# Performance work log

Measured on AMD Instinct MI355X. Metric: run time of the kernel, lower is better.

Reference implementation:

```python
import math
import jax
import jax.numpy as jnp
from jax import lax

D_MODEL = 2048
BATCH = 2
SEQ = 4096
DEPTH = 4

N_MIXERS = 2
N_CONV_LAYERS = (DEPTH + 1) // 2
N_NSA_LAYERS = DEPTH // 2
CONV_WIDTH = 3
NSA_HEADS = 16
NSA_HEAD_DIM = 128
NSA_KV_GROUPS = 4
NSA_HPG = NSA_HEADS // NSA_KV_GROUPS
NSA_Q_COLS = NSA_HEADS * NSA_HEAD_DIM
NSA_KV_COLS = NSA_KV_GROUPS * NSA_HEAD_DIM
NSA_N_KV = 6
NSA_GATE_COLS = 3 * NSA_HEADS
NSA_IN_COLS = NSA_Q_COLS + NSA_N_KV * NSA_KV_COLS + NSA_GATE_COLS
CMP_BLOCK = 32
CMP_STRIDE = 16
CMP_HIDDEN = 256
SEL_BLOCK = 64
SEL_TOPK = 16
WINDOW = 512
Q_BLOCK = 128
FORCE_SCORE = 1e4
NEG_INF = -1e30
REL_BUCKETS = 32
REL_MAX_DIST = 128
PEER_HEADS = 8
PEER_NKEYS = 128
PEER_EXPERTS = PEER_NKEYS ** 2
PEER_DKEY = 256
PEER_TOPK = 16
PEER_CHUNK = 128
NORM_EPS = 1e-6


def rmsnorm(x, g):
    xf = x.astype(jnp.float32)
    y = xf * lax.rsqrt(jnp.mean(xf * xf, axis=-1, keepdims=True) + NORM_EPS)
    return (y * g.astype(jnp.float32)).astype(x.dtype)


def masked_softmax(logits, valid):
    z = jnp.where(valid, logits.astype(jnp.float32), NEG_INF)
    return jax.nn.softmax(z, axis=-1) * valid


def t5_bucket(dist):
    n = jnp.maximum(dist, 0)
    max_exact = REL_BUCKETS // 2
    nf = jnp.maximum(n, 1).astype(jnp.float32)
    large = max_exact + (jnp.log(nf / max_exact) / math.log(REL_MAX_DIST / max_exact)
                         * (REL_BUCKETS - max_exact)).astype(jnp.int32)
    large = jnp.minimum(large, REL_BUCKETS - 1)
    return jnp.where(n < max_exact, n, large)


def shortconv_mixer(h, w_in, conv_k, w_out):
    D = h.shape[-1]
    b_gate, c_gate, u = jnp.split(h @ w_in, 3, axis=-1)
    z = c_gate * u
    zc = lax.conv_general_dilated(z, conv_k[:, None, :], window_strides=(1,),
                                  padding=[(CONV_WIDTH - 1, 0)],
                                  dimension_numbers=('NWC', 'WIO', 'NWC'),
                                  feature_group_count=D)
    return (b_gate * zc) @ w_out


def compress_blocks(tok, blk_idx, pos, w1, w2):
    B, G, _, dh = tok.shape
    blocks = tok[:, :, blk_idx] + pos
    flat = blocks.reshape(B, G, blk_idx.shape[0], CMP_BLOCK * dh)
    return jax.nn.gelu(flat @ w1) @ w2


def nsa_mixer(h, w_in, cmp_pos_k, cmp_pos_v, cmp_w1_k, cmp_w2_k, cmp_w1_v, cmp_w2_v, w_out, rel_bias):
    B, S, _ = h.shape
    G, R, dh = NSA_KV_GROUPS, NSA_HPG, NSA_HEAD_DIM
    n_c = (S - CMP_BLOCK) // CMP_STRIDE + 1
    n_sel = S // SEL_BLOCK
    k_top = min(SEL_TOPK, n_sel)
    nq = S // Q_BLOCK
    scale = dh ** -0.5

    proj = h @ w_in
    q = proj[..., :NSA_Q_COLS].reshape(B, S, G, R, dh).transpose(0, 2, 3, 1, 4)
    kv = proj[..., NSA_Q_COLS:NSA_Q_COLS + NSA_N_KV * NSA_KV_COLS]
    kv = kv.reshape(B, S, NSA_N_KV, G, dh).transpose(2, 0, 3, 1, 4)
    k_cmp_tok, v_cmp_tok, k_sel, v_sel, k_win, v_win = kv[0], kv[1], kv[2], kv[3], kv[4], kv[5]
    gate_logits = proj[..., NSA_Q_COLS + NSA_N_KV * NSA_KV_COLS:].astype(jnp.float32)
    gates = jax.nn.sigmoid(gate_logits).reshape(B, S, 3, G, R).transpose(2, 0, 3, 4, 1)[..., None]

    blk_idx = jnp.arange(n_c)[:, None] * CMP_STRIDE + jnp.arange(CMP_BLOCK)[None]
    k_c = compress_blocks(k_cmp_tok, blk_idx, cmp_pos_k, cmp_w1_k, cmp_w2_k)
    v_c = compress_blocks(v_cmp_tok, blk_idx, cmp_pos_v, cmp_w1_v, cmp_w2_v)
    c_start = jnp.arange(n_c) * CMP_STRIDE
    c_end = c_start + CMP_BLOCK - 1
    j_sel = jnp.arange(n_sel)
    overlap = ((c_start[:, None] < (j_sel[None] + 1) * SEL_BLOCK)
               & (j_sel[None] * SEL_BLOCK <= c_end[:, None])).astype(jnp.float32)

    k_blocks = k_sel.reshape(B, G, n_sel, SEL_BLOCK, dh)
    v_blocks = v_sel.reshape(B, G, n_sel, SEL_BLOCK, dh)
    kw_pad = jnp.pad(k_win, ((0, 0), (0, 0), (WINDOW, 0), (0, 0)))
    vw_pad = jnp.pad(v_win, ((0, 0), (0, 0), (WINDOW, 0), (0, 0)))
    b_ix = jnp.arange(B)[:, None, None, None]
    g_ix = jnp.arange(G)[None, :, None, None]
    rb_heads = rel_bias.reshape(REL_BUCKETS, G, R)

    def head_bias(dist):
        return jnp.moveaxis(rb_heads[t5_bucket(dist)], (2, 3), (0, 1))

    def block(args):
        q_blk, i = args
        t = i * Q_BLOCK + jnp.arange(Q_BLOCK)
        dist_c = t[:, None] - c_end[None]
        lc = jnp.einsum('bgrqd,bgcd->bgrqc', q_blk, k_c) * scale + head_bias(dist_c)
        p_c = masked_softmax(lc, dist_c >= 0)
        o_c = jnp.einsum('bgrqc,bgcd->bgrqd', p_c.astype(v_c.dtype), v_c)
        imp = jnp.einsum('bgrqc,cj->bgqj', p_c, overlap)
        cur = t // SEL_BLOCK
        forced = (j_sel[None] == 0) | (j_sel[None] == cur[:, None]) | (j_sel[None] == cur[:, None] - 1)
        causal_j = j_sel[None] * SEL_BLOCK <= t[:, None]
        score = jnp.where(forced, FORCE_SCORE, jnp.where(causal_j, imp, -1.0))
        _, sel = lax.top_k(score, k_top)
        kg = k_blocks[b_ix, g_ix, sel]
        vg = v_blocks[b_ix, g_ix, sel]
        pos_s = sel[..., None] * SEL_BLOCK + jnp.arange(SEL_BLOCK)
        dist_s = t[:, None, None] - pos_s
        bias_s = jnp.moveaxis(rb_heads[t5_bucket(dist_s), g_ix[..., None]], -1, 2)
        ls = jnp.einsum('bgrqd,bgqkld->bgrqkl', q_blk, kg) * scale + bias_s
        p_s = masked_softmax(ls.reshape(B, G, R, Q_BLOCK, k_top * SEL_BLOCK),
                             (dist_s >= 0).reshape(B, G, 1, Q_BLOCK, k_top * SEL_BLOCK))
        p_s = p_s.reshape(B, G, R, Q_BLOCK, k_top, SEL_BLOCK)
        o_s = jnp.einsum('bgrqkl,bgqkld->bgrqd', p_s.astype(vg.dtype), vg)
        kw = lax.dynamic_slice_in_dim(kw_pad, i * Q_BLOCK, Q_BLOCK + WINDOW, axis=2)
        vw = lax.dynamic_slice_in_dim(vw_pad, i * Q_BLOCK, Q_BLOCK + WINDOW, axis=2)
        pos_w = i * Q_BLOCK - WINDOW + jnp.arange(Q_BLOCK + WINDOW)
        dist_w = t[:, None] - pos_w[None]
        valid_w = (dist_w >= 0) & (dist_w < WINDOW) & (pos_w[None] >= 0)
        lw = jnp.einsum('bgrqd,bgkd->bgrqk', q_blk, kw) * scale + head_bias(dist_w)
        p_w = masked_softmax(lw, valid_w)
        o_w = jnp.einsum('bgrqk,bgkd->bgrqd', p_w.astype(vw.dtype), vw)
        return o_c, o_s, o_w

    q_blocks = jnp.moveaxis(q.reshape(B, G, R, nq, Q_BLOCK, dh), 3, 0)
    o_c, o_s, o_w = lax.map(block, (q_blocks, jnp.arange(nq)))

    def unblock(o):
        return jnp.moveaxis(o, 0, 3).reshape(B, G, R, S, dh)

    o = gates[0] * unblock(o_c) + gates[1] * unblock(o_s) + gates[2] * unblock(o_w)
    o = o.transpose(0, 3, 1, 2, 4).reshape(B, S, NSA_Q_COLS).astype(h.dtype)
    return o @ w_out


def peer_ffn(h, w_q, sub_keys, u_emb, v_emb):
    B, S, D = h.shape
    T = B * S
    xt = h.reshape(T, D)
    q = (xt @ w_q).reshape(T, PEER_HEADS, 2, PEER_DKEY // 2)
    s = jnp.einsum('thpd,hpnd->thpn', q, sub_keys).astype(jnp.float32)
    s1, i1 = lax.top_k(s[:, :, 0], PEER_TOPK)
    s2, i2 = lax.top_k(s[:, :, 1], PEER_TOPK)
    cand = (s1[..., :, None] + s2[..., None, :]).reshape(T, PEER_HEADS, PEER_TOPK * PEER_TOPK)
    cand_idx = (i1[..., :, None] * PEER_NKEYS + i2[..., None, :]).reshape(T, PEER_HEADS, PEER_TOPK * PEER_TOPK)
    top_s, top_pos = lax.top_k(cand, PEER_TOPK)
    idx = jnp.take_along_axis(cand_idx, top_pos, axis=-1).reshape(T, PEER_HEADS * PEER_TOPK)
    gate = jax.nn.softmax(top_s, axis=-1).reshape(T, PEER_HEADS * PEER_TOPK).astype(h.dtype)
    n_chunk = T // PEER_CHUNK

    def chunk(args):
        x_c, idx_c, g_c = args
        act = jax.nn.gelu(jnp.einsum('ckd,cd->ck', u_emb[idx_c], x_c))
        return jnp.einsum('ck,ckd->cd', g_c * act, v_emb[idx_c])

    out = lax.map(chunk, (xt.reshape(n_chunk, PEER_CHUNK, D),
                          idx.reshape(n_chunk, PEER_CHUNK, -1),
                          gate.reshape(n_chunk, PEER_CHUNK, -1)))
    return out.reshape(B, S, D)


def setup_inputs(seed: int = 0) -> dict:
    key = jax.random.key(seed)
    ks = jax.random.split(key, 22)
    D = D_MODEL
    dh = NSA_HEAD_DIM

    def nrm(k, shape, scale):
        return jax.random.normal(k, shape, jnp.float32) * scale

    return {
        'x': nrm(ks[0], (BATCH, SEQ, D), 1.0),
        'rel_bias': nrm(ks[1], (REL_BUCKETS, NSA_HEADS), 0.5),
        'mix_norm': 1.0 + nrm(ks[2], (DEPTH, D), 0.01),
        'ffn_norm': 1.0 + nrm(ks[3], (DEPTH, D), 0.01),
        'final_norm': 1.0 + nrm(ks[4], (D,), 0.01),
        'conv_w_in': nrm(ks[5], (N_CONV_LAYERS, D, 3 * D), D ** -0.5),
        'conv_kernel': nrm(ks[6], (N_CONV_LAYERS, CONV_WIDTH, D), CONV_WIDTH ** -0.5),
        'conv_w_out': nrm(ks[7], (N_CONV_LAYERS, D, D), D ** -0.5),
        'nsa_w_in': nrm(ks[8], (N_NSA_LAYERS, D, NSA_IN_COLS), D ** -0.5),
        'nsa_cmp_pos_k': nrm(ks[9], (N_NSA_LAYERS, CMP_BLOCK, dh), 0.02),
        'nsa_cmp_pos_v': nrm(ks[10], (N_NSA_LAYERS, CMP_BLOCK, dh), 0.02),
        'nsa_cmp_w1_k': nrm(ks[11], (N_NSA_LAYERS, CMP_BLOCK * dh, CMP_HIDDEN), (CMP_BLOCK * dh) ** -0.5),
        'nsa_cmp_w2_k': nrm(ks[12], (N_NSA_LAYERS, CMP_HIDDEN, dh), CMP_HIDDEN ** -0.5),
# ... rest of the reference not shown
```

## Files before the change

### kernel.hip

```cpp
#include <hip/hip_runtime.h>
#include <cstdio>
#include <cstdint>

#ifndef MK_N_LAUNCHES
#define MK_N_LAUNCHES 1
#endif

#ifndef PROBE_MASK
#define PROBE_MASK 0
#endif
#ifndef PROBE_TSKIP
#define PROBE_TSKIP 0
#endif
#define PROBE_U ((PROBE_MASK >> 14) & 1)
#define PROBE_V ((PROBE_MASK >> 15) & 1)
#define PROBE_UF ((PROBE_MASK >> 16) & 1)
#define PROBE_VF ((PROBE_MASK >> 17) & 1)
#define PROBE_UC ((PROBE_MASK >> 18) & 1)
#define LAS __attribute__((address_space(3)))
#define GAS __attribute__((address_space(1)))
typedef unsigned short bf16_t;
typedef short bf16x8 __attribute__((ext_vector_type(8)));
typedef short s16x4 __attribute__((ext_vector_type(4)));
typedef short v4i16_t __attribute__((ext_vector_type(4)));
typedef float f32x2 __attribute__((ext_vector_type(2)));
typedef _Float16 h16x2 __attribute__((ext_vector_type(2)));
typedef float f32x4 __attribute__((ext_vector_type(4)));
// ... 122 lines not shown
                if (u.pn < 8) {
#pragma unroll
                    for (int bj = 0; bj < 2; ++bj) { const f32x4 v0 = acc[ai][bj][m][0] * r, v1 = acc[ai][bj][m][1] * r;
                        u32x4 w; w.x = cvtpk(v0[0], v0[1]); w.y = cvtpk(v0[2], v0[3]); w.z = cvtpk(v1[0], v1[1]); w.w = cvtpk(v1[2], v1[3]);
                        *(u32x4*)(Bg + grow * DM + u.pn * 256 + bj * HALF + wc * 32 + 8 * fq) = w; }
                } else {
                    const float r2 = r * r;
                    const f32x4 v0 = acc[ai][0][m][0] * acc[ai][1][m][0] * r2, v1 = acc[ai][0][m][1] * acc[ai][1][m][1] * r2;
                    u32x4 w; w.x = cvtpk(v0[0], v0[1]); w.y = cvtpk(v0[2], v0[3]); w.z = cvtpk(v1[0], v1[1]); w.w = cvtpk(v1[2], v1[3]);
                    *(u32x4*)(Z + grow * DM + (u.pn - 8) * 128 + wc * 32 + 8 * fq) = w;
                }
            }
    }
};
struct EpiResid {
    static constexpr bool PERM = false;
    const float* base; float* H; bf16_t* Hb; float* ssq;
    __device__ __forceinline__ void operator()(const Acc& acc, const Unit& u, int wr, int wc, int fr, int fq) const {
#pragma unroll
        for (int ai = 0; ai < 2; ++ai)
#pragma unroll
            for (int m = 0; m < 4; ++m) {
                const int lr = ai * HALF + wr * 64 + m * 16 + fr; const size_t grow = (size_t)u.pm * BM + lr; const size_t off = grow * DM + u.pn * 256 + wc * 32 + 4 * fq;
                float s = 0.f;
#pragma unroll
                for (int bj = 0; bj < 2; ++bj)
#pragma unroll
                    for (int n = 0; n < 2; ++n) { const f32x4 b = *(const f32x4*)(base + off + bj * HALF + n * 16); const f32x4 o = b + acc[ai][bj][m][n];
                        *(f32x4*)(H + off + bj * HALF + n * 16) = o; s += (o[0] * o[0] + o[1] * o[1]) + (o[2] * o[2] + o[3] * o[3]);
                        u32x2 w; w.x = cvtpk(o[0], o[1]); w.y = cvtpk(o[2], o[3]); *(u32x2*)(Hb + off + bj * HALF + n * 16) = w; }
                s += __shfl_xor(s, 16); s += __shfl_xor(s, 32);
                if (fq == 0) ssq[grow * 32 + u.pn * 4 + wc] = s;
            }
    }
};
struct EpiNsaIn {
    static constexpr bool PERM = true;
    bf16_t* Q; bf16_t* KV; float* gates; const LAS float* rs;
    __device__ __forceinline__ void operator()(const Acc& acc, const Unit& u, int wr, int wc, int fr, int fq) const {
#pragma unroll
        for (int ai = 0; ai < 2; ++ai)
#pragma unroll
            for (int m = 0; m < 4; ++m) {
                const int lr = ai * HALF + wr * 64 + m * 16 + fr; const float r = rs[u.ord * 256 + lr]; const size_t grow = (size_t)u.pm * BM + lr;
                if (u.pn < 8) {
// ... 798 lines not shown
}
#undef SEC_BEGIN
}


__device__ __forceinline__ void xcd_align(unsigned* cnt, unsigned nloc, int wave, int lane) {
    asm volatile("" ::: "memory"); __builtin_amdgcn_s_barrier(); asm volatile("" ::: "memory");
    if (wave == 0) {
        if (lane == 0) { (void)__hip_atomic_fetch_add(cnt, 1u, RLX_AGENT); }
        unsigned sp = 0u;
        while ((unsigned)__builtin_amdgcn_readfirstlane((int)__hip_atomic_load(cnt, RLX_AGENT)) < nloc) { __builtin_amdgcn_s_sleep(1); if (++sp > 40000u) break; }
    }
    asm volatile("" ::: "memory"); __builtin_amdgcn_s_barrier(); asm volatile("" ::: "memory");
}
namespace peer {
constexpr int LISTS = 0, IDXO = 90112, GATEO = 106496, SUO = 122880;
constexpr int XQO = 0, KEYO = 65536, HISTO = 81920, SXO = 86016;
static_assert(SUO + 16384 <= RING_BYTES && SXO + 256 + 2048 <= IDXO, "PEER tail LDS map");
__device__ __forceinline__ unsigned ford(float f) { const unsigned u = __float_as_uint(f); return (u & 0x80000000u) ? ~u : (u | 0x80000000u); }
__device__ __forceinline__ float finv(unsigned k) { return __uint_as_float((k & 0x80000000u) ? (k & 0x7fffffffu) : ~k); }
#define INS16(L, x) do { unsigned _x = (x); _Pragma("unroll") for (int _s = 0; _s < 16; ++_s) { const unsigned _h = L[_s] > _x ? L[_s] : _x; _x = L[_s] > _x ? _x : L[_s]; L[_s] = _h; } } while (0)

template <int TSKIP> __device__ __forceinline__ void tail_phase(const Frame& F, const Args& a, int layer, const bf16_t* SC, const float* H, const float* ssq, float* Ho, bf16_t* Hb, float* ssqo, float* outp, const unsigned char* Ub, const unsigned char* Vb, const float* Usc, const float* Vsc, unsigned* align_cnt, unsigned nloc) {
    LAS unsigned char* lds = F.lds; const int w = F.wave;
    LAS float* sc = (LAS float*)lds; LAS unsigned* lists = (LAS unsigned*)(lds + LISTS); LAS int* idxs = (LAS int*)(lds + IDXO); LAS float* gts = (LAS float*)(lds + GATEO); LAS float* sus = (LAS float*)(lds + SUO);
    const float* gain = a.ffn_norm + (size_t)layer * DM;
    for (int tile = blockIdx.x; tile < T / 32; tile += F.G) {
        const int t0 = tile * 32;
        int lane = F.lane; asm volatile("" : "+v"(lane)); const int tid = w * 64 + lane;
        unsigned L[16];
#pragma unroll
        for (int s = 0; s < 16; ++s) L[s] = 0u;
#define TK_CE(a_, b_) do { const unsigned h_ = (a_) > (b_) ? (a_) : (b_); (b_) = (a_) > (b_) ? (b_) : (a_); (a_) = h_; } while (0)
#define TK_SCAN() do { _Pragma("unroll") for (int g = 0; g < ((TSKIP & 4) ? 0 : 8); ++g) { unsigned K_[16]; \
            _Pragma("unroll") for (int i = 0; i < 8; ++i) { const unsigned dw = scw[tid * 65 + 8 * g + i]; \
                K_[2 * i] = (ford(bf_lo(dw)) & ~0x7Fu) | (unsigned)(127 - (16 * g + 2 * i)); K_[2 * i + 1] = (ford(bf_hi(dw)) & ~0x7Fu) | (unsigned)(127 - (16 * g + 2 * i + 1)); } \
            SORT_NET \
            _Pragma("unroll") for (int i = 0; i < 16; ++i) L[i] = L[i] > K_[15 - i] ? L[i] : K_[15 - i]; \
// ... 4 lines not shown
            LAS unsigned* scw = (LAS unsigned*)lds;
            u32x4 scv[16];
#pragma unroll
            for (int k = 0; k < 16; ++k) { const int f = tid + 512 * k, tok = f >> 8, hp = (f >> 4) & 15, q = f & 15; scv[k] = *(const u32x4*)(SC + (size_t)(t0 + tok) * DM + hp * 128 + 8 * q); }
            __syncthreads();
#pragma unroll
            for (int k = 0; k < 16; ++k) { const int f = tid + 512 * k, tok = f >> 8, hp = (f >> 4) & 15, q = f & 15; LAS unsigned* d = scw + (tok * 16 + hp) * 65 + 4 * q; d[0] = scv[k][0]; d[1] = scv[k][1]; d[2] = scv[k][2]; d[3] = scv[k][3]; }
            __syncthreads();
            TK_SCAN();
        }
#undef SORT_NET
#undef BITONIC_NET
#undef TK_CE
#undef TK_SCAN
        __syncthreads();
#pragma unroll
        for (int s = 0; s < 16; ++s) lists[tid * 17 + s] = L[s];
        __syncthreads();
        if (tid < 256 && !(TSKIP & 16)) {
            const int tok = tid >> 3, h = tid & 7; const int ta = (tok * 16 + h * 2) * 17, tb = ta + 17;
            float s1[16], s2[16];
#pragma unroll
            for (int s = 0; s < 16; ++s) { s1[s] = finv(lists[ta + s] & ~0x7Fu); s2[s] = finv(lists[tb + s] & ~0x7Fu); }
            unsigned C[16];
#pragma unroll
            for (int s = 0; s < 16; ++s) C[s] = 0u;
#pragma unroll
            for (int x = 0; x < 16; ++x)
#pragma unroll
                for (int y = 0; y < 16; ++y) if ((x + 1) * (y + 1) <= 16) { const unsigned key = (ford(s1[x] + s2[y]) & ~0xFFu) | (unsigned)(255 - (x * 16 + y)); INS16(C, key); }
            float ts[16]; float sum = 0.f; const float mx = finv(C[0] & ~0xFFu);
#pragma unroll
            for (int s = 0; s < 16; ++s) { ts[s] = __builtin_amdgcn_exp2f((finv(C[s] & ~0xFFu) - mx) * LOG2E); sum += ts[s]; }
            const float inv = 1.0f / sum;
#pragma unroll
            for (int s = 0; s < 16; ++s) { const int pos = 255 - (int)(C[s] & 0xFFu), x = pos >> 4, y = pos & 15;
                const int i1 = 127 - (int)(lists[ta + x] & 0x7Fu), i2 = 127 - (int)(lists[tb + y] & 0x7Fu);
                const int e = i1 * 128 + i2; idxs[tok * 128 + h * 16 + s] = e; gts[tok * 128 + h * 16 + s] = ts[s] * inv * Vsc[e] * 256.0f; sus[tok * 128 + h * 16 + s] = Usc[e]; }
        }
        __syncthreads();
        LAS unsigned char* xql = lds + XQO; LAS float* sxl = (LAS float*)(lds + SXO); LAS unsigned* keys = (LAS unsigned*)(lds + KEYO); LAS unsigned* hist = (LAS unsigned*)(lds + HISTO);
        f32x4 hpre[4][8]; float ppre[4];
#pragma unroll
        for (int it4 = 0; it4 < 4; ++it4) { const size_t t = (size_t)t0 + w + 8 * it4;
#pragma unroll
            for (int m = 0; m < 8; ++m) hpre[it4][m] = *(const f32x4*)(H + t * DM + 256 * m + 4 * lane);
            ppre[it4] = lane < 32 ? ssq[t * 32 + lane] : 0.f; }
        f32x4 gpre[8];
#pragma unroll
        for (int m = 0; m < 8; ++m) gpre[m] = *(const f32x4*)(gain + 256 * m + 4 * lane);
#pragma unroll
        for (int it4 = 0; it4 < ((TSKIP & 8) ? 0 : 4); ++it4) {
            const int tl = w + 8 * it4;
            int ln = lane; asm volatile("" : "+v"(ln));
            float pss = ppre[it4]; pss = wave_sum(pss);
            const float rstd = rsqrtf(pss * (1.0f / DM) + EPS);
            {
                float xv[2][16]; float am = 0.f;
#pragma unroll
                for (int j = 0; j < 2; ++j)
#pragma unroll
                    for (int i = 0; i < 4; ++i) { const f32x4 h4 = hpre[it4][i + 4 * j], g4 = gpre[i + 4 * j];
#pragma unroll
                        for (int c = 0; c < 4; ++c) { xv[j][4 * i + c] = h4[c] * rstd * g4[c]; am = __builtin_fmaxf(am, __builtin_fabsf(xv[j][4 * i + c])); } }
                am = __builtin_fmaxf(am, dpp_f<0xB1>(am)); am = __builtin_fmaxf(am, dpp_f<0x4E>(am)); am = __builtin_fmaxf(am, dpp_f<0x141>(am)); am = __builtin_fmaxf(am, dpp_f<0x140>(am));
                am = __builtin_fmaxf(__builtin_fmaxf(__builtin_bit_cast(float, __builtin_amdgcn_readlane(__builtin_bit_cast(int, am), 0)), __builtin_bit_cast(float, __builtin_amdgcn_readlane(__builtin_bit_cast(int, am), 16))),
                                     __builtin_fmaxf(__builtin_bit_cast(float, __builtin_amdgcn_readlane(__builtin_bit_cast(int, am), 32)), __builtin_bit_cast(float, __builtin_amdgcn_readlane(__builtin_bit_cast(int, am), 48))));
                const float qs = am > 0.f ? 119.0f / am : 1.0f;
                if (ln == 0) sxl[tl] = am > 0.f ? am * (1.0f / 119.0f) : 1.0f;
                float sx = 0.f; u32x4 ph, pl;
#pragma unroll
                for (int i = 0; i < 4; ++i) { unsigned wh = 0u, wl = 0u;
#pragma unroll
                    for (int c = 0; c < 4; ++c) { const int x0 = (int)__builtin_rintf(xv[0][4 * i + c] * qs), x1 = (int)__builtin_rintf(xv[1][4 * i + c] * qs); sx += (float)(x0 + x1);
                        const int l0 = ((x0 + 8) & 15) - 8, l1 = ((x1 + 8) & 15) - 8, h0 = (x0 - l0) >> 4, h1 = (x1 - l1) >> 4;
                        wh |= (((unsigned)h0 & 15u) | (((unsigned)h1 & 15u) << 4)) << (8 * c); wl |= (((unsigned)l0 & 15u) | (((unsigned)l1 & 15u) << 4)) << (8 * c); }
                    ph[i] = wh; pl[i] = wl; }
                *(LAS u32x4*)(xql + tl * 2048 + 16 * ln) = ph; *(LAS u32x4*)(xql + tl * 2048 + 1024 + 16 * ln) = pl;
                sx = wave_sum(sx);
                if (ln == 0) sxl[32 + tl] = 0.5f * sx;
            }
        }
        { int td = tid; asm volatile("" : "+v"(td)); hist[td] = 0u; }
        __syncthreads();
        {
            int td = tid; asm volatile("" : "+v"(td));
            unsigned mykey[8];
#pragma unroll
            for (int q = 0; q < 8; ++q) { const int pid = td + 512 * q; const unsigned e = (unsigned)idxs[pid]; mykey[q] = (e << 12) | (unsigned)pid; (void)__hip_atomic_fetch_add(hist + (e >> 6), 1u, __ATOMIC_RELAXED, __HIP_MEMORY_SCOPE_WORKGROUP); }
            __syncthreads();
            if (w == 0) {
                int lane_s = lane; asm volatile("" : "+v"(lane_s));
                unsigned c[4]; unsigned s4 = 0u;
#pragma unroll
                for (int k = 0; k < 4; ++k) { c[k] = hist[4 * lane_s + k]; s4 += c[k]; }
                unsigned inc = s4;
#pragma unroll
// ... 35 lines not shown
                if (align_cnt && (b & 15) == 0) xcd_align(align_cnt + (b >> 3) * 64, nloc, w, lane);
                CO_LOAD(B, kB, kvB); CO_KEYS(kvB, b + 3); __builtin_amdgcn_sched_barrier(0);
                CO_COMP(A, kA);
                CO_LOAD(A, kA, kvA); CO_KEYS(kvA, (b + 4) & 63); __builtin_amdgcn_sched_barrier(0);
                CO_COMP(B, kB);
            }
            CO_LOAD(B, kB, kvB); __builtin_amdgcn_sched_barrier(0);
            CO_COMP(A, kA); __builtin_amdgcn_sched_barrier(0);
            CO_COMP(B, kB);
            }
#undef CO_KEYS
#undef CO_LOAD
#undef CO_COMP
        }
        __syncthreads();
        LAS unsigned* keysv = (LAS unsigned*)(lds + XQO);
        if (!(TSKIP & 32)) for (int s4 = 0; s4 < 4; ++s4) {
            int ln = lane; asm volatile("" : "+v"(ln));
            unsigned kq[2]; int pos[2];
#pragma unroll
            for (int q = 0; q < 2; ++q) { const int pid = (w + 8 * s4) * 128 + ln + 64 * q; kq[q] = ((unsigned)idxs[pid] << 12) | (unsigned)pid; pos[q] = 0; }
            int prefix = 0;
            for (int k = 0; k < 16; ++k) {
                int base = prefix;
#pragma unroll
                for (int q = 0; q < 2; ++q) { const bool hit = (int)(kq[q] >> 22) == k; const unsigned long long m = __ballot(hit);
                    const int r = (int)__builtin_amdgcn_mbcnt_hi((unsigned)(m >> 32), __builtin_amdgcn_mbcnt_lo((unsigned)m, 0u)); pos[q] = hit ? base + r : pos[q]; base += __popcll(m); }
                prefix = base;
            }
#pragma unroll
            for (int q = 0; q < 2; ++q) keysv[512 * w + 128 * s4 + pos[q]] = kq[q];
        }
        LDS_WAIT(); asm volatile("" ::: "memory");
        for (int pr = 0; pr < 2; ++pr) {
            int ln = lane; asm volatile("" : "+v"(ln));
            h16x2 out[2][16];
#pragma unroll
            for (int sl = 0; sl < 2; ++sl)
#pragma unroll
                for (int i = 0; i < 16; ++i) out[sl][i] = (h16x2){(_Float16)0.f, (_Float16)0.f};
            const LAS unsigned* ka = keysv + 512 * w + 256 * pr;
            f32x4 hres[2][8];
#pragma unroll
            for (int sl = 0; sl < 2; ++sl)
#pragma unroll
                for (int m = 0; m < 8; ++m) hres[sl][m] = *(const f32x4*)(H + ((size_t)t0 + w + 8 * (2 * pr + sl)) * DM + 256 * m + 4 * ln);
#define PV_KEYS(kv, b_) do { kv[0] = *(const LAS u32x4*)(ka + (b_) * 4); kv[1] = *(const LAS u32x4*)(ka + 128 + (b_) * 4); } while (0)
#define PV_LOAD(buf, wv, kv) do { _Pragma("unroll") for (int rr = 0; rr < 8; ++rr) { const unsigned key = (unsigned)__builtin_amdgcn_readfirstlane((int)kv[rr >> 2][rr & 3]); \
        buf[rr] = *(const u32x4*)(Vb + (size_t)((PROBE_VF && rep_ == 0) ? (key >> 24) : (key >> 12)) * EROW + 16 * ln); wv[rr] = sus[key & 4095u]; } } while (0)
#define PEER_ACC(buf_, sl_, wgt_) do { const _Float16 wh_ = (_Float16)(wgt_); const h16x2 w2 = (h16x2){wh_, wh_}; _Pragma("unroll") for (int i = 0; i < 4; ++i) { \
        out[sl_][4 * i + 0] = __builtin_elementwise_fma(w2, __builtin_bit_cast(h16x2, __builtin_amdgcn_cvt_scalef32_pk_f16_fp4(buf_[i], 1.0f, 0)), out[sl_][4 * i + 0]); out[sl_][4 * i + 1] = __builtin_elementwise_fma(w2, __builtin_bit_cast(h16x2, __builtin_amdgcn_cvt_scalef32_pk_f16_fp4(buf_[i], 1.0f, 1)), out[sl_][4 * i + 1]); \
        out[sl_][4 * i + 2] = __builtin_elementwise_fma(w2, __builtin_bit_cast(h16x2, __builtin_amdgcn_cvt_scalef32_pk_f16_fp4(buf_[i], 1.0f, 2)), out[sl_][4 * i + 2]); out[sl_][4 * i + 3] = __builtin_elementwise_fma(w2, __builtin_bit_cast(h16x2, __builtin_amdgcn_cvt_scalef32_pk_f16_fp4(buf_[i], 1.0f, 3)), out[sl_][4 * i + 3]); } } while (0)
#define PV_COMP(buf, wv) do { _Pragma("unroll") for (int rr = 0; rr < 8; ++rr) { if (rr < 4) PEER_ACC(buf[rr], 0, wv[rr]); else PEER_ACC(buf[rr], 1, wv[rr]); \
            if (rr < 7) asm volatile("" : "+v"(buf[rr + 1 < 8 ? rr + 1 : 7])); } } while (0)
            if (!(TSKIP & 2)) for (int rep_ = 0; rep_ < (PROBE_V ? 2 : 1); ++rep_) {
                if (PROBE_V && rep_ == 1) {
#pragma unroll
                    for (int sl = 0; sl < 2; ++sl)
#pragma unroll
                        for (int i = 0; i < 16; ++i) { asm volatile("" :: "v"(out[sl][i])); out[sl][i] = (h16x2){(_Float16)0.f, (_Float16)0.f}; }
                }
                u32x4 A[8], B[8], kvA[2], kvB[2]; float wA[8], wB[8];
                PV_KEYS(kvA, 0); PV_KEYS(kvB, 1);
                PV_LOAD(A, wA, kvA); PV_KEYS(kvA, 2);
                for (int b = 0; b < 30; b += 2) {
                    if (align_cnt && (b & 15) == 0) xcd_align(align_cnt + (8 + pr * 4 + (b >> 3)) * 64, nloc, w, lane);
                    PV_LOAD(B, wB, kvB); PV_KEYS(kvB, b + 3); __builtin_amdgcn_sched_barrier(0);
                    PV_COMP(A, wA);
                    PV_LOAD(A, wA, kvA); PV_KEYS(kvA, (b + 4) & 31); __builtin_amdgcn_sched_barrier(0);
                    PV_COMP(B, wB);
                }
                PV_LOAD(B, wB, kvB); __builtin_amdgcn_sched_barrier(0);
                PV_COMP(A, wA); __builtin_amdgcn_sched_barrier(0);
                PV_COMP(B, wB);
            }
#undef PV_KEYS
#undef PV_LOAD
#undef PEER_ACC
#undef PV_COMP
#pragma unroll
            for (int sl = 0; sl < 2; ++sl) {
                const size_t t = (size_t)t0 + w + 8 * (2 * pr + sl);
                float s2 = 0.f; float of[2][16];
#pragma unroll
                for (int j = 0; j < 2; ++j)
#pragma unroll
                    for (int i = 0; i < 4; ++i) { const f32x4 h4 = hres[sl][i + 4 * j];
#pragma unroll
                        for (int c = 0; c < 4; ++c) { const float v_ = (float)out[sl][4 * i + c][j] * (1.0f / 256.0f) + h4[c]; of[j][4 * i + c] = v_; s2 += v_ * v_; } }
                s2 = wave_sum(s2);
                if (layer == DEPTH - 1) {
                    const float r2 = rsqrtf(s2 * (1.0f / DM) + EPS);
#pragma unroll
                    for (int j = 0; j < 2; ++j)
#pragma unroll
                        for (int i = 0; i < 4; ++i) { const int e0 = 256 * (i + 4 * j) + 4 * ln; const f32x4 g4 = *(const f32x4*)(a.final_norm + e0); f32x4 o;
#pragma unroll
                            for (int c = 0; c < 4; ++c) o[c] = of[j][4 * i + c] * r2 * g4[c];
                            *(f32x4*)(outp + t * DM + e0) = o; }
                } else {
#pragma unroll
                    for (int j = 0; j < 2; ++j) {
#pragma unroll
                        for (int i = 0; i < 4; ++i) { const int e0 = 256 * (i + 4 * j) + 4 * ln; f32x4 o;
#pragma unroll
                            for (int c = 0; c < 4; ++c) o[c] = of[j][4 * i + c];
                            *(f32x4*)(Ho + t * DM + e0) = o; }
#pragma unroll
                        for (int i = 0; i < 4; ++i) { const int e0 = 256 * (i + 4 * j) + 4 * ln; u32x2 o;
                            o.x = cvtpk(of[j][4 * i], of[j][4 * i + 1]); o.y = cvtpk(of[j][4 * i + 2], of[j][4 * i + 3]);
                            *(u32x2*)(Hb + t * DM + e0) = o; }
                    }
                    if (ln < 32) ssqo[t * 32 + ln] = ln == 0 ? s2 : 0.f;
                }
            }
        }
    }
}
}

constexpr int CW_BAR = 4096, CW_ALIGN = 32768;
static_assert((CW_ALIGN + DEPTH * 16 * 16 * 64) * 4 <= (int)CTL_ZERO_BYTES, "CTL words inside the memset region");
// ... 35 lines not shown
    for (int L = 0; L < DEPTH; ++L) {
        const int pb = 2 + 8 * L, j = L >> 1;

        if ((L & 1) == 0) {
            if (EN(2) && IN(pb + 0)) { PH_BEGIN;
                pg8::PlainOrder S; S.init(Hb, DM, (bf16_t*)(ws + WS_WCIN) + (size_t)j * NCIN * DM, DM, T, NCIN, F.G, (int)blockIdx.x);
                fill_rstd(P, S, ssq);
                pg8::EpiConvIn E{(bf16_t*)(ws + WS_BG), (bf16_t*)(ws + WS_Z), rs};
                if (PROBE(2)) { pg8::gemm_phase<DM, DM, DM>(F.lds, P.tid, S, E); __syncthreads(); }
                pg8::gemm_phase<DM, DM, DM>(F.lds, P.tid, S, E);
                SEAM(pb + 0);
            }
            if (EN(3) && IN(pb + 1)) { PH_BEGIN; if (PROBE(3)) { conv_gate_phase(P, (const bf16_t*)(ws + WS_BG), (const bf16_t*)(ws + WS_Z), a.conv_kernel + (size_t)j * 3 * DM, (bf16_t*)(ws + WS_Y)); __syncthreads(); } conv_gate_phase(P, (const bf16_t*)(ws + WS_BG), (const bf16_t*)(ws + WS_Z), a.conv_kernel + (size_t)j * 3 * DM, (bf16_t*)(ws + WS_Y)); SEAM(pb + 1); }
            if (EN(4) && IN(pb + 4)) { PH_BEGIN;
                pg8::PlainOrder S; S.init((bf16_t*)(ws + WS_Y), DM, (bf16_t*)(ws + WS_WCOUT) + (size_t)j * DM * DM, DM, T, DM, F.G, (int)blockIdx.x);
                pg8::EpiResid E{L == 0 ? a.x : (const float*)H, H, Hb, ssq};
                pg8::gemm_phase<DM, DM, DM>(F.lds, P.tid, S, E);
                SEAM(pb + 4);
            }
        } else {
            if (EN(5) && IN(pb + 0)) { PH_BEGIN;
                pg8::PlainOrder S; S.init(Hb, DM, (bf16_t*)(ws + WS_WNIN) + (size_t)j * NNPAD * DM, DM, T, NNPAD, F.G, (int)blockIdx.x);
                fill_rstd(P, S, ssq);
                pg8::EpiNsaIn E{(bf16_t*)(ws + WS_BG), (bf16_t*)(ws + WS_KV), (float*)(ws + WS_GATES), rs};
                if (PROBE(5)) { pg8::gemm_phase<DM, DM, DM>(F.lds, P.tid, S, E); __syncthreads(); }
                const int nbusy = ((T / 256) * (NNPAD / 256)) % F.G, lay = L == 1 ? 2 : 3;
                if (nbusy == 0) convert_expert_rows(a, ws, P.lane, lay * NEXP, lay * NEXP + CONV_SPLIT, (int)blockIdx.x * 8 + F.wave, F.G * 8, 1);
                pg8::gemm_phase<DM, DM, DM>(F.lds, P.tid, S, E);
                if (nbusy != 0 && (int)blockIdx.x >= nbusy) convert_expert_rows(a, ws, P.lane, lay * NEXP, lay * NEXP + CONV_SPLIT, ((int)blockIdx.x - nbusy) * 8 + F.wave, (F.G - nbusy) * 8, 1);
                SEAM(pb + 0);
            }
// ... 9 lines not shown
            }
            if (EN(7) && IN(pb + 2)) { PH_BEGIN;
                if (PROBE(7)) { cmp_finalize_phase(P, (const bf16_t*)(ws + WS_SLAB), (const float*)(ws + WS_BIAS1P) + (size_t)j * 2 * 64 * 256, a.cmp_w2_k + (size_t)j * 256 * 128, a.cmp_w2_v + (size_t)j * 256 * 128,
                                   (bf16_t*)(ws + WS_KC), (bf16_t*)(ws + WS_VC)); __syncthreads(); }
                cmp_finalize_phase(P, (const bf16_t*)(ws + WS_SLAB), (const float*)(ws + WS_BIAS1P) + (size_t)j * 2 * 64 * 256, a.cmp_w2_k + (size_t)j * 256 * 128, a.cmp_w2_v + (size_t)j * 256 * 128,
                                   (bf16_t*)(ws + WS_KC), (bf16_t*)(ws + WS_VC));
                SEAM(pb + 2);
            }
            if (EN(8) && IN(pb + 3)) { PH_BEGIN;
                if (PROBE(8)) { att::attn_phase<PROBE_SKIP>(P, (const bf16_t*)(ws + WS_BG), (const bf16_t*)(ws + WS_KV), (const bf16_t*)(ws + WS_KC), (const bf16_t*)(ws + WS_VC), (const float*)(ws + WS_GATES), a.rel_bias, (bf16_t*)(ws + WS_O)); __syncthreads(); }
                att::attn_phase<0>(P, (const bf16_t*)(ws + WS_BG), (const bf16_t*)(ws + WS_KV), (const bf16_t*)(ws + WS_KC), (const bf16_t*)(ws + WS_VC), (const float*)(ws + WS_GATES), a.rel_bias, (bf16_t*)(ws + WS_O));
                SEAM(pb + 3);
            }
            if (EN(9) && IN(pb + 4)) { PH_BEGIN;
                pg8::PlainOrder S; S.init((bf16_t*)(ws + WS_O), DM, (bf16_t*)(ws + WS_WNOUT) + (size_t)j * DM * DM, DM, T, DM, F.G, (int)blockIdx.x);
                pg8::EpiResid E{L == 0 ? a.x : (const float*)H, H, Hb, ssq};
                pg8::gemm_phase<DM, DM, DM>(F.lds, P.tid, S, E);
                SEAM(pb + 4);
            }
        }
        if (EN(10) && IN(pb + 5)) { PH_BEGIN;
            pg8::PlainOrder S; S.init(Hb, DM, (bf16_t*)(ws + WS_WPT) + (size_t)L * DM * DM, DM, T, DM, F.G, (int)blockIdx.x);
            fill_rstd(P, S, ssq);
            pg8::EpiScores E{(bf16_t*)(ws + WS_SC), rs};
            if (PROBE(10)) { pg8::gemm_phase<DM, DM, DM>(F.lds, P.tid, S, E); __syncthreads(); }
            pg8::gemm_phase<DM, DM, DM>(F.lds, P.tid, S, E);
            SEAM(pb + 5);
        }
        if (EN(11) && IN(pb + 6)) { PH_BEGIN;
            if (PROBE(11)) { peer::tail_phase<PROBE_TSKIP>(P, a, L, (const bf16_t*)(ws + WS_SC), H, ssq, (float*)(ws + WS_SLAB), (bf16_t*)(ws + WS_O), (float*)(ws + WS_BG), (float*)(ws + WS_SLAB), ws + WS_UB + (size_t)L * NEXP * EROW, ws + WS_VB + (size_t)L * NEXP * EROW, (const float*)(ws + WS_USC) + (size_t)L * NEXP, (const float*)(ws + WS_VSC) + (size_t)L * NEXP, nullptr, 1u); __syncthreads(); }
            peer::tail_phase<0>(P, a, L, (const bf16_t*)(ws + WS_SC), H, ssq, H, Hb, ssq, a.out, ws + WS_UB + (size_t)L * NEXP * EROW, ws + WS_VB + (size_t)L * NEXP * EROW, (const float*)(ws + WS_USC) + (size_t)L * NEXP, (const float*)(ws + WS_VSC) + (size_t)L * NEXP,
                             MK_N_LAUNCHES == 1 ? (unsigned*)(ws + WS_CTL) + CW_ALIGN + ((L * 16 + (int)xb_xcc_id()) * 16) * 64 : nullptr, MISC[8]);
            SEAM(pb + 6);
        }
    }
#undef IN
#undef EN
#undef SEAM
#undef PH_BEGIN
}

extern "C" void kernel_launch(void* const* d_in, const int* in_sizes, int n_in, void* d_out, int out_size, void* d_ws, size_t ws_size, hipStream_t stream) {
    static int grid = 0;
    if (grid == 0) {
        if (n_in != 20 || out_size != T * DM || ws_size < WS_END) { fprintf(stderr, "kernel_launch: unexpected shapes (n_in %d out %d ws %zu)\n", n_in, out_size, ws_size); grid = -1; return; }
        int dev = 0, cus = 0, per_cu = 0;
        if (hipGetDevice(&dev) != hipSuccess || hipDeviceGetAttribute(&cus, hipDeviceAttributeMultiprocessorCount, dev) != hipSuccess) { grid = -1; return; }
// ... 27 lines not shown
```

Before: 3.169 ms.

## Keep residual stream in bf16 only and restructure PEER tail phase

Drops the fp32 residual copy H: the residual GEMM epilogue now reads and writes only the bf16 residual with wider vector stores, and the PEER tail reads bf16 hidden states. The tail phase overlaps top-k merging (waves 0-3) with normalization and quantization (waves 4-7), stores lists as vectorized LDS rows, and precomputes per-slot fp16 weights in LDS with buffer loads for value rows. It also disables the XCD alignment barrier by default. This cuts global memory traffic and LDS work, at the cost of accumulating the residual in bf16, which loses precision across layers.

```diff
diff --git a/kernel.hip b/kernel.hip
--- a/kernel.hip
+++ b/kernel.hip
@@ -11,6 +11,9 @@
 #endif
 #ifndef PROBE_TSKIP
 #define PROBE_TSKIP 0
+#endif
+#ifndef USE_ALIGN
+#define USE_ALIGN 0
 #endif
 #define PROBE_U ((PROBE_MASK >> 14) & 1)
 #define PROBE_V ((PROBE_MASK >> 15) & 1)
@@ -163,21 +166,23 @@
     }
 };
 struct EpiResid {
-    static constexpr bool PERM = false;
-    const float* base; float* H; bf16_t* Hb; float* ssq;
+    static constexpr bool PERM = true;
+    const float* base32; bf16_t* Hb; float* ssq;
     __device__ __forceinline__ void operator()(const Acc& acc, const Unit& u, int wr, int wc, int fr, int fq) const {
 #pragma unroll
         for (int ai = 0; ai < 2; ++ai)
 #pragma unroll
             for (int m = 0; m < 4; ++m) {
-                const int lr = ai * HALF + wr * 64 + m * 16 + fr; const size_t grow = (size_t)u.pm * BM + lr; const size_t off = grow * DM + u.pn * 256 + wc * 32 + 4 * fq;
+                const int lr = ai * HALF + wr * 64 + m * 16 + fr; const size_t grow = (size_t)u.pm * BM + lr; const size_t off = grow * DM + u.pn * 256 + wc * 32 + 8 * fq;
                 float s = 0.f;
 #pragma unroll
-                for (int bj = 0; bj < 2; ++bj)
-#pragma unroll
-                    for (int n = 0; n < 2; ++n) { const f32x4 b = *(const f32x4*)(base + off + bj * HALF + n * 16); const f32x4 o = b + acc[ai][bj][m][n];
-                        *(f32x4*)(H + off + bj * HALF + n * 16) = o; s += (o[0] * o[0] + o[1] * o[1]) + (o[2] * o[2] + o[3] * o[3]);
-                        u32x2 w; w.x = cvtpk(o[0], o[1]); w.y = cvtpk(o[2], o[3]); *(u32x2*)(Hb + off + bj * HALF + n * 16) = w; }
+                for (int bj = 0; bj < 2; ++bj) { f32x4 b0, b1;
+                    if (base32) { b0 = *(const f32x4*)(base32 + off + bj * HALF); b1 = *(const f32x4*)(base32 + off + bj * HALF + 4); }
+                    else { const u32x4 hb = *(const u32x4*)(Hb + off + bj * HALF); b0 = (f32x4){bf_lo(hb.x), bf_hi(hb.x), bf_lo(hb.y), bf_hi(hb.y)}; b1 = (f32x4){bf_lo(hb.z), bf_hi(hb.z), bf_lo(hb.w), bf_hi(hb.w)}; }
+                    const f32x4 o0 = b0 + acc[ai][bj][m][0], o1 = b1 + acc[ai][bj][m][1];
+                    s += ((o0[0] * o0[0] + o0[1] * o0[1]) + (o0[2] * o0[2] + o0[3] * o0[3])) + ((o1[0] * o1[0] + o1[1] * o1[1]) + (o1[2] * o1[2] + o1[3] * o1[3]));
+                    u32x4 w; w.x = cvtpk(o0[0], o0[1]); w.y = cvtpk(o0[2], o0[3]); w.z = cvtpk(o1[0], o1[1]); w.w = cvtpk(o1[2], o1[3]);
+                    *(u32x4*)(Hb + off + bj * HALF) = w; }
                 s += __shfl_xor(s, 16); s += __shfl_xor(s, 32);
                 if (fq == 0) ssq[grow * 32 + u.pn * 4 + wc] = s;
             }
@@ -1006,14 +1011,14 @@
     asm volatile("" ::: "memory"); __builtin_amdgcn_s_barrier(); asm volatile("" ::: "memory");
 }
 namespace peer {
-constexpr int LISTS = 0, IDXO = 90112, GATEO = 106496, SUO = 122880;
+constexpr int LISTS = 0, LISTB = 139264  , IDXO = 90112, GATEO = 106496, SUO = 122880;
 constexpr int XQO = 0, KEYO = 65536, HISTO = 81920, SXO = 86016;
-static_assert(SUO + 16384 <= RING_BYTES && SXO + 256 + 2048 <= IDXO, "PEER tail LDS map");
+static_assert(SUO + 16384 <= LISTB && LISTB + 16384 <= RING_BYTES && SXO + 256 + 2048 <= IDXO, "PEER tail LDS map");
 __device__ __forceinline__ unsigned ford(float f) { const unsigned u = __float_as_uint(f); return (u & 0x80000000u) ? ~u : (u | 0x80000000u); }
 __device__ __forceinline__ float finv(unsigned k) { return __uint_as_float((k & 0x80000000u) ? (k & 0x7fffffffu) : ~k); }
 #define INS16(L, x) do { unsigned _x = (x); _Pragma("unroll") for (int _s = 0; _s < 16; ++_s) { const unsigned _h = L[_s] > _x ? L[_s] : _x; _x = L[_s] > _x ? _x : L[_s]; L[_s] = _h; } } while (0)
 
-template <int TSKIP> __device__ __forceinline__ void tail_phase(const Frame& F, const Args& a, int layer, const bf16_t* SC, const float* H, const float* ssq, float* Ho, bf16_t* Hb, float* ssqo, float* outp, const unsigned char* Ub, const unsigned char* Vb, const float* Usc, const float* Vsc, unsigned* align_cnt, unsigned nloc) {
+template <int TSKIP> __device__ __forceinline__ void tail_phase(const Frame& F, const Args& a, int layer, const bf16_t* SC, const bf16_t* Hin, const float* ssq, bf16_t* Hb, float* ssqo, float* outp, const unsigned char* Ub, const unsigned char* Vb, const float* Usc, const float* Vsc, unsigned* align_cnt, unsigned nloc) {
     LAS unsigned char* lds = F.lds; const int w = F.wave;
     LAS float* sc = (LAS float*)lds; LAS unsigned* lists = (LAS unsigned*)(lds + LISTS); LAS int* idxs = (LAS int*)(lds + IDXO); LAS float* gts = (LAS float*)(lds + GATEO); LAS float* sus = (LAS float*)(lds + SUO);
     const float* gain = a.ffn_norm + (size_t)layer * DM;
@@ -1048,14 +1053,20 @@
 #undef TK_CE
 #undef TK_SCAN
         __syncthreads();
-#pragma unroll
-        for (int s = 0; s < 16; ++s) lists[tid * 17 + s] = L[s];
+        {
+            LAS unsigned* lw = (LAS unsigned*)(lds + ((tid & 1) ? LISTB : KEYO)) + (tid >> 1) * 16;
+#pragma unroll
+            for (int c = 0; c < 4; ++c) *(LAS u32x4*)(lw + 4 * c) = (u32x4){L[4 * c], L[4 * c + 1], L[4 * c + 2], L[4 * c + 3]};
+        }
         __syncthreads();
-        if (tid < 256 && !(TSKIP & 16)) {
-            const int tok = tid >> 3, h = tid & 7; const int ta = (tok * 16 + h * 2) * 17, tb = ta + 17;
+        LAS unsigned char* xql = lds + XQO; LAS float* sxl = (LAS float*)(lds + SXO); LAS unsigned* keys = (LAS unsigned*)(lds + KEYO); LAS unsigned* hist = (LAS unsigned*)(lds + HISTO);
+        if (tid < 256) { if (!(TSKIP & 16)) {
+            const int tok = tid >> 3, h = tid & 7; const LAS unsigned* la = (const LAS unsigned*)(lds + KEYO) + tid * 16; const LAS unsigned* lb = (const LAS unsigned*)(lds + LISTB) + tid * 16;
             float s1[16], s2[16];
 #pragma unroll
-            for (int s = 0; s < 16; ++s) { s1[s] = finv(lists[ta + s] & ~0x7Fu); s2[s] = finv(lists[tb + s] & ~0x7Fu); }
+            for (int c = 0; c < 4; ++c) { const u32x4 va_ = *(const LAS u32x4*)(la + 4 * c), vb_ = *(const LAS u32x4*)(lb + 4 * c);
+#pragma unroll
+                for (int x = 0; x < 4; ++x) { s1[4 * c + x] = finv(va_[x] & ~0x7Fu); s2[4 * c + x] = finv(vb_[x] & ~0x7Fu); } }
             unsigned C[16];
 #pragma unroll
             for (int s = 0; s < 16; ++s) C[s] = 0u;
@@ -1069,24 +1080,24 @@
             const float inv = 1.0f / sum;
 #pragma unroll
             for (int s = 0; s < 16; ++s) { const int pos = 255 - (int)(C[s] & 0xFFu), x = pos >> 4, y = pos & 15;
-                const int i1 = 127 - (int)(lists[ta + x] & 0x7Fu), i2 = 127 - (int)(lists[tb + y] & 0x7Fu);
+                const int i1 = 127 - (int)(la[x] & 0x7Fu), i2 = 127 - (int)(lb[y] & 0x7Fu);
                 const int e = i1 * 128 + i2; idxs[tok * 128 + h * 16 + s] = e; gts[tok * 128 + h * 16 + s] = ts[s] * inv * Vsc[e] * 256.0f; sus[tok * 128 + h * 16 + s] = Usc[e]; }
-        }
-        __syncthreads();
-        LAS unsigned char* xql = lds + XQO; LAS float* sxl = (LAS float*)(lds + SXO); LAS unsigned* keys = (LAS unsigned*)(lds + KEYO); LAS unsigned* hist = (LAS unsigned*)(lds + HISTO);
-        f32x4 hpre[4][8]; float ppre[4];
-#pragma unroll
-        for (int it4 = 0; it4 < 4; ++it4) { const size_t t = (size_t)t0 + w + 8 * it4;
-#pragma unroll
-            for (int m = 0; m < 8; ++m) hpre[it4][m] = *(const f32x4*)(H + t * DM + 256 * m + 4 * lane);
-            ppre[it4] = lane < 32 ? ssq[t * 32 + lane] : 0.f; }
-        f32x4 gpre[8];
-#pragma unroll
-        for (int m = 0; m < 8; ++m) gpre[m] = *(const f32x4*)(gain + 256 * m + 4 * lane);
-#pragma unroll
-        for (int it4 = 0; it4 < ((TSKIP & 8) ? 0 : 4); ++it4) {
-            const int tl = w + 8 * it4;
+        } }
+        else if (!(TSKIP & 8)) {
             int ln = lane; asm volatile("" : "+v"(ln));
+            f32x4 gpre[8];
+#pragma unroll
+            for (int m = 0; m < 8; ++m) gpre[m] = *(const f32x4*)(gain + 256 * m + 4 * ln);
+            for (int bt = 0; bt < 2; ++bt) {
+                u32x2 hpre[4][8]; float ppre[4];
+#pragma unroll
+                for (int it4 = 0; it4 < 4; ++it4) { const size_t t = (size_t)t0 + (w - 4) + 4 * (4 * bt + it4);
+#pragma unroll
+                    for (int m = 0; m < 8; ++m) hpre[it4][m] = *(const u32x2*)(Hin + t * DM + 256 * m + 4 * ln);
+                    ppre[it4] = ln < 32 ? ssq[t * 32 + ln] : 0.f; }
+#pragma unroll
+                for (int it4 = 0; it4 < 4; ++it4) {
+                    const int tl = (w - 4) + 4 * (4 * bt + it4);
             float pss = ppre[it4]; pss = wave_sum(pss);
             const float rstd = rsqrtf(pss * (1.0f / DM) + EPS);
             {
@@ -1094,7 +1105,7 @@
 #pragma unroll
                 for (int j = 0; j < 2; ++j)
 #pragma unroll
-                    for (int i = 0; i < 4; ++i) { const f32x4 h4 = hpre[it4][i + 4 * j], g4 = gpre[i + 4 * j];
+                    for (int i = 0; i < 4; ++i) { const u32x2 hb_ = hpre[it4][i + 4 * j]; const f32x4 h4 = (f32x4){bf_lo(hb_.x), bf_hi(hb_.x), bf_lo(hb_.y), bf_hi(hb_.y)}, g4 = gpre[i + 4 * j];
 #pragma unroll
                         for (int c = 0; c < 4; ++c) { xv[j][4 * i + c] = h4[c] * rstd * g4[c]; am = __builtin_fmaxf(am, __builtin_fabsf(xv[j][4 * i + c])); } }
                 am = __builtin_fmaxf(am, dpp_f<0xB1>(am)); am = __builtin_fmaxf(am, dpp_f<0x4E>(am)); am = __builtin_fmaxf(am, dpp_f<0x141>(am)); am = __builtin_fmaxf(am, dpp_f<0x140>(am));
@@ -1114,7 +1125,10 @@
                 sx = wave_sum(sx);
                 if (ln == 0) sxl[32 + tl] = 0.5f * sx;
             }
-        }
+                }
+            }
+        }
+        __syncthreads();
         { int td = tid; asm volatile("" : "+v"(td)); hist[td] = 0u; }
         __syncthreads();
         {
@@ -1180,7 +1194,7 @@
 #undef CO_COMP
         }
         __syncthreads();
-        LAS unsigned* keysv = (LAS unsigned*)(lds + XQO);
+        LAS unsigned* keysv = (LAS unsigned*)(lds + XQO); LAS unsigned* wsv = (LAS unsigned*)(lds + XQO + 16384);
         if (!(TSKIP & 32)) for (int s4 = 0; s4 < 4; ++s4) {
             int ln = lane; asm volatile("" : "+v"(ln));
             unsigned kq[2]; int pos[2];
@@ -1195,7 +1209,8 @@
                 prefix = base;
             }
 #pragma unroll
-            for (int q = 0; q < 2; ++q) keysv[512 * w + 128 * s4 + pos[q]] = kq[q];
+            for (int q = 0; q < 2; ++q) { const _Float16 wh_ = (_Float16)sus[kq[q] & 4095u]; const h16x2 w2_ = (h16x2){wh_, wh_};
+                keysv[512 * w + 128 * s4 + pos[q]] = (kq[q] >> 12) << 10; wsv[512 * w + 128 * s4 + pos[q]] = __builtin_bit_cast(unsigned, w2_); }
         }
         LDS_WAIT(); asm volatile("" ::: "memory");
         for (int pr = 0; pr < 2; ++pr) {
@@ -1205,19 +1220,20 @@
             for (int sl = 0; sl < 2; ++sl)
 #pragma unroll
                 for (int i = 0; i < 16; ++i) out[sl][i] = (h16x2){(_Float16)0.f, (_Float16)0.f};
-            const LAS unsigned* ka = keysv + 512 * w + 256 * pr;
-            f32x4 hres[2][8];
+            const LAS unsigned* ka = keysv + 512 * w + 256 * pr; const LAS unsigned* wa = wsv + 512 * w + 256 * pr;
+            const __amdgpu_buffer_rsrc_t vrs = __builtin_amdgcn_make_buffer_rsrc((void*)Vb, 0, NEXP * EROW, 0x00020000);
+            u32x2 hres[2][8];
 #pragma unroll
             for (int sl = 0; sl < 2; ++sl)
 #pragma unroll
-                for (int m = 0; m < 8; ++m) hres[sl][m] = *(const f32x4*)(H + ((size_t)t0 + w + 8 * (2 * pr + sl)) * DM + 256 * m + 4 * ln);
-#define PV_KEYS(kv, b_) do { kv[0] = *(const LAS u32x4*)(ka + (b_) * 4); kv[1] = *(const LAS u32x4*)(ka + 128 + (b_) * 4); } while (0)
-#define PV_LOAD(buf, wv, kv) do { _Pragma("unroll") for (int rr = 0; rr < 8; ++rr) { const unsigned key = (unsigned)__builtin_amdgcn_readfirstlane((int)kv[rr >> 2][rr & 3]); \
-        buf[rr] = *(const u32x4*)(Vb + (size_t)((PROBE_VF && rep_ == 0) ? (key >> 24) : (key >> 12)) * EROW + 16 * ln); wv[rr] = sus[key & 4095u]; } } while (0)
-#define PEER_ACC(buf_, sl_, wgt_) do { const _Float16 wh_ = (_Float16)(wgt_); const h16x2 w2 = (h16x2){wh_, wh_}; _Pragma("unroll") for (int i = 0; i < 4; ++i) { \
+                for (int m = 0; m < 8; ++m) hres[sl][m] = *(const u32x2*)(Hin + ((size_t)t0 + w + 8 * (2 * pr + sl)) * DM + 256 * m + 4 * ln);
+#define PV_KEYS(kv, b_) do { kv[0] = *(const LAS u32x4*)(ka + (b_) * 4); kv[1] = *(const LAS u32x4*)(ka + 128 + (b_) * 4); kv[2] = *(const LAS u32x4*)(wa + (b_) * 4); kv[3] = *(const LAS u32x4*)(wa + 128 + (b_) * 4); } while (0)
+#define PV_LOAD(buf, wv, kv) do { _Pragma("unroll") for (int rr = 0; rr < 8; ++rr) { const int off_ = __builtin_amdgcn_readfirstlane((int)kv[rr >> 2][rr & 3]); \
+        buf[rr] = __builtin_bit_cast(u32x4, __builtin_amdgcn_raw_buffer_load_b128(vrs, 16 * ln, off_, 0)); } wv[0] = kv[2]; wv[1] = kv[3]; } while (0)
+#define PEER_ACC(buf_, sl_, wgt_) do { const h16x2 w2 = __builtin_bit_cast(h16x2, (unsigned)(wgt_)); _Pragma("unroll") for (int i = 0; i < 4; ++i) { \
         out[sl_][4 * i + 0] = __builtin_elementwise_fma(w2, __builtin_bit_cast(h16x2, __builtin_amdgcn_cvt_scalef32_pk_f16_fp4(buf_[i], 1.0f, 0)), out[sl_][4 * i + 0]); out[sl_][4 * i + 1] = __builtin_elementwise_fma(w2, __builtin_bit_cast(h16x2, __builtin_amdgcn_cvt_scalef32_pk_f16_fp4(buf_[i], 1.0f, 1)), out[sl_][4 * i + 1]); \
         out[sl_][4 * i + 2] = __builtin_elementwise_fma(w2, __builtin_bit_cast(h16x2, __builtin_amdgcn_cvt_scalef32_pk_f16_fp4(buf_[i], 1.0f, 2)), out[sl_][4 * i + 2]); out[sl_][4 * i + 3] = __builtin_elementwise_fma(w2, __builtin_bit_cast(h16x2, __builtin_amdgcn_cvt_scalef32_pk_f16_fp4(buf_[i], 1.0f, 3)), out[sl_][4 * i + 3]); } } while (0)
-#define PV_COMP(buf, wv) do { _Pragma("unroll") for (int rr = 0; rr < 8; ++rr) { if (rr < 4) PEER_ACC(buf[rr], 0, wv[rr]); else PEER_ACC(buf[rr], 1, wv[rr]); \
+#define PV_COMP(buf, wv) do { _Pragma("unroll") for (int rr = 0; rr < 8; ++rr) { if (rr < 4) PEER_ACC(buf[rr], 0, wv[0][rr & 3]); else PEER_ACC(buf[rr], 1, wv[1][rr & 3]); \
             if (rr < 7) asm volatile("" : "+v"(buf[rr + 1 < 8 ? rr + 1 : 7])); } } while (0)
             if (!(TSKIP & 2)) for (int rep_ = 0; rep_ < (PROBE_V ? 2 : 1); ++rep_) {
                 if (PROBE_V && rep_ == 1) {
@@ -1226,7 +1242,7 @@
 #pragma unroll
                         for (int i = 0; i < 16; ++i) { asm volatile("" :: "v"(out[sl][i])); out[sl][i] = (h16x2){(_Float16)0.f, (_Float16)0.f}; }
                 }
-                u32x4 A[8], B[8], kvA[2], kvB[2]; float wA[8], wB[8];
+                u32x4 A[8], B[8], kvA[4], kvB[4], wA[2], wB[2];
                 PV_KEYS(kvA, 0); PV_KEYS(kvB, 1);
                 PV_LOAD(A, wA, kvA); PV_KEYS(kvA, 2);
                 for (int b = 0; b < 30; b += 2) {
@@ -1251,7 +1267,7 @@
 #pragma unroll
                 for (int j = 0; j < 2; ++j)
 #pragma unroll
-                    for (int i = 0; i < 4; ++i) { const f32x4 h4 = hres[sl][i + 4 * j];
+                    for (int i = 0; i < 4; ++i) { const u32x2 hb_ = hres[sl][i + 4 * j]; const f32x4 h4 = (f32x4){bf_lo(hb_.x), bf_hi(hb_.x), bf_lo(hb_.y), bf_hi(hb_.y)};
 #pragma unroll
                         for (int c = 0; c < 4; ++c) { const float v_ = (float)out[sl][4 * i + c][j] * (1.0f / 256.0f) + h4[c]; of[j][4 * i + c] = v_; s2 += v_ * v_; } }
                 s2 = wave_sum(s2);
@@ -1267,11 +1283,6 @@
                 } else {
 #pragma unroll
                     for (int j = 0; j < 2; ++j) {
-#pragma unroll
-                        for (int i = 0; i < 4; ++i) { const int e0 = 256 * (i + 4 * j) + 4 * ln; f32x4 o;
-#pragma unroll
-                            for (int c = 0; c < 4; ++c) o[c] = of[j][4 * i + c];
-                            *(f32x4*)(Ho + t * DM + e0) = o; }
 #pragma unroll
                         for (int i = 0; i < 4; ++i) { const int e0 = 256 * (i + 4 * j) + 4 * ln; u32x2 o;
                             o.x = cvtpk(of[j][4 * i], of[j][4 * i + 1]); o.y = cvtpk(of[j][4 * i + 2], of[j][4 * i + 3]);
@@ -1337,7 +1348,7 @@
             if (EN(3) && IN(pb + 1)) { PH_BEGIN; if (PROBE(3)) { conv_gate_phase(P, (const bf16_t*)(ws + WS_BG), (const bf16_t*)(ws + WS_Z), a.conv_kernel + (size_t)j * 3 * DM, (bf16_t*)(ws + WS_Y)); __syncthreads(); } conv_gate_phase(P, (const bf16_t*)(ws + WS_BG), (const bf16_t*)(ws + WS_Z), a.conv_kernel + (size_t)j * 3 * DM, (bf16_t*)(ws + WS_Y)); SEAM(pb + 1); }
             if (EN(4) && IN(pb + 4)) { PH_BEGIN;
                 pg8::PlainOrder S; S.init((bf16_t*)(ws + WS_Y), DM, (bf16_t*)(ws + WS_WCOUT) + (size_t)j * DM * DM, DM, T, DM, F.G, (int)blockIdx.x);
-                pg8::EpiResid E{L == 0 ? a.x : (const float*)H, H, Hb, ssq};
+                pg8::EpiResid E{L == 0 ? a.x : nullptr, Hb, ssq};
                 pg8::gemm_phase<DM, DM, DM>(F.lds, P.tid, S, E);
                 SEAM(pb + 4);
             }
@@ -1377,7 +1388,7 @@
             }
             if (EN(9) && IN(pb + 4)) { PH_BEGIN;
                 pg8::PlainOrder S; S.init((bf16_t*)(ws + WS_O), DM, (bf16_t*)(ws + WS_WNOUT) + (size_t)j * DM * DM, DM, T, DM, F.G, (int)blockIdx.x);
-                pg8::EpiResid E{L == 0 ? a.x : (const float*)H, H, Hb, ssq};
+                pg8::EpiResid E{L == 0 ? a.x : nullptr, Hb, ssq};
                 pg8::gemm_phase<DM, DM, DM>(F.lds, P.tid, S, E);
                 SEAM(pb + 4);
             }
@@ -1391,9 +1402,9 @@
             SEAM(pb + 5);
         }
         if (EN(11) && IN(pb + 6)) { PH_BEGIN;
-            if (PROBE(11)) { peer::tail_phase<PROBE_TSKIP>(P, a, L, (const bf16_t*)(ws + WS_SC), H, ssq, (float*)(ws + WS_SLAB), (bf16_t*)(ws + WS_O), (float*)(ws + WS_BG), (float*)(ws + WS_SLAB), ws + WS_UB + (size_t)L * NEXP * EROW, ws + WS_VB + (size_t)L * NEXP * EROW, (const float*)(ws + WS_USC) + (size_t)L * NEXP, (const float*)(ws + WS_VSC) + (size_t)L * NEXP, nullptr, 1u); __syncthreads(); }
-            peer::tail_phase<0>(P, a, L, (const bf16_t*)(ws + WS_SC), H, ssq, H, Hb, ssq, a.out, ws + WS_UB + (size_t)L * NEXP * EROW, ws + WS_VB + (size_t)L * NEXP * EROW, (const float*)(ws + WS_USC) + (size_t)L * NEXP, (const float*)(ws + WS_VSC) + (size_t)L * NEXP,
-                             MK_N_LAUNCHES == 1 ? (unsigned*)(ws + WS_CTL) + CW_ALIGN + ((L * 16 + (int)xb_xcc_id()) * 16) * 64 : nullptr, MISC[8]);
+            if (PROBE(11)) { peer::tail_phase<PROBE_TSKIP>(P, a, L, (const bf16_t*)(ws + WS_SC), Hb, ssq, (bf16_t*)(ws + WS_O), (float*)(ws + WS_BG), (float*)(ws + WS_SLAB), ws + WS_UB + (size_t)L * NEXP * EROW, ws + WS_VB + (size_t)L * NEXP * EROW, (const float*)(ws + WS_USC) + (size_t)L * NEXP, (const float*)(ws + WS_VSC) + (size_t)L * NEXP, nullptr, 1u); __syncthreads(); }
+            peer::tail_phase<0>(P, a, L, (const bf16_t*)(ws + WS_SC), Hb, ssq, Hb, ssq, a.out, ws + WS_UB + (size_t)L * NEXP * EROW, ws + WS_VB + (size_t)L * NEXP * EROW, (const float*)(ws + WS_USC) + (size_t)L * NEXP, (const float*)(ws + WS_VSC) + (size_t)L * NEXP,
+                             (MK_N_LAUNCHES == 1 && USE_ALIGN) ? (unsigned*)(ws + WS_CTL) + CW_ALIGN + ((L * 16 + (int)xb_xcc_id()) * 16) * 64 : nullptr, MISC[8]);
             SEAM(pb + 6);
         }
     }
```

Measured after the change: 2.881 ms (median of 2 runs). 1.1x faster.
